# Optimization experiments

Measured on AMD Instinct MI355X. Metric: run time of the kernel, lower is better.

Reference implementation:

```python
"""Hybrid bidirectional encoder trunk: DEPTH sandwich-normalised residual layers.

Each layer:
  h  = RMSNorm_pre(x)
  z  = h @ W_in                      single combined projection, columns partitioned into
                                     [MLA c_q | MLA c_kv | MLA k_rope | dilated q | dilated k | dilated v |
                                      diff q | diff k | diff v | 3 branch gates]
  A  = multi-head latent attention (low-rank q and kv, decoupled shared rotary key), dense, bidirectional
  B  = dilated sliding-window attention, patterns (128,1),(512,4),(2048,16), keys gathered by stride,
       groups combined with weights proportional to their softmax denominators (+ T5 relative bias)
  C  = differential attention (two softmax maps, learned lambda, per-head RMSNorm) (+ T5 relative bias)
  m  = sum_b sigmoid(g_b(h)) * (branch_b @ W_branch_b)   per-channel gated merge
  x  = x + RMSNorm_post(m @ W_out)
  x  = x + RMSNorm_post2(relu(RMSNorm_pre2(x) @ W_up)^2 @ W_down)
Inputs: x (BATCH, SEQ, D_MODEL) float32, positions (BATCH, SEQ) int32, parameters stacked over DEPTH,
one T5 bias table (32, 20) shared by all layers. Output: (BATCH, SEQ, D_MODEL).
"""
import math
import jax, jax.numpy as jnp
from jax import lax
import numpy as np

D_MODEL = 1024
BATCH = 8
SEQ = 4096
DEPTH = 4

MLA_HEADS = 8
MLA_Q_RANK = 256
MLA_KV_RANK = 128
MLA_NOPE = 64
MLA_ROPE = 32
MLA_V = 64
ROPE_BASE = 10000.0
DIL_PATTERNS = ((128, 1), (512, 4), (2048, 16))
DIL_GROUPS = 3
DIL_HEADS = 4
DIL_QK = 64
DIL_V = 128
DIFF_HEADS = 4
DIFF_QK = 64
DIFF_V = 2 * DIFF_QK
REL_BUCKETS = 32
REL_MAX_DIST = 128
DIL_BIAS_COLS = DIL_GROUPS * DIL_HEADS
N_BIAS = DIL_BIAS_COLS + 2 * DIFF_HEADS
N_BRANCH = 3
BRANCH_W = 512
D_FF = 4 * D_MODEL
Q_BLOCK = 128
EPS = 1e-6
NEG = -1e30

COL_SIZES = (
    MLA_Q_RANK, MLA_KV_RANK, MLA_ROPE,
    DIL_GROUPS * DIL_HEADS * DIL_QK, DIL_GROUPS * DIL_HEADS * DIL_QK, DIL_HEADS * DIL_V,
    2 * DIFF_HEADS * DIFF_QK, 2 * DIFF_HEADS * DIFF_QK, DIFF_HEADS * DIFF_V,
    N_BRANCH * D_MODEL,
)
IN_COLS = sum(COL_SIZES)
COL_SPLITS = tuple(int(v) for v in np.cumsum(COL_SIZES)[:-1])


f32 = jnp.float32


def _rmsnorm(x, g):
    x32 = x.astype(f32)
    y = x32 * lax.rsqrt(jnp.mean(x32 * x32, axis=-1, keepdims=True) + EPS)
    return (y * g.astype(f32)).astype(x.dtype)


def _rope(x, pos):
    half = x.shape[-1] // 2
    inv = ROPE_BASE ** (-jnp.arange(half, dtype=f32) / half)
    ang = pos.astype(f32)[:, :, None] * inv
    cos = jnp.cos(ang)[:, :, None, :]
    sin = jnp.sin(ang)[:, :, None, :]
    x32 = x.astype(f32)
    x1, x2 = x32[..., :half], x32[..., half:]
    return jnp.concatenate([x1 * cos - x2 * sin, x2 * cos + x1 * sin], axis=-1).astype(x.dtype)


def _rel_bucket(rel):
    nb = REL_BUCKETS // 2
    max_exact = nb // 2
    ret = jnp.where(rel > 0, nb, 0)
    n = jnp.abs(rel)
    large = max_exact + (jnp.log(jnp.maximum(n, 1).astype(f32) / max_exact)
                         / math.log(REL_MAX_DIST / max_exact) * (nb - max_exact)).astype(jnp.int32)
    large = jnp.minimum(large, nb - 1)
    return ret + jnp.where(n < max_exact, n, large)


def _to_blocks(x):
    b, s = x.shape[:2]
    x = x.reshape((b, s // Q_BLOCK, Q_BLOCK) + x.shape[2:])
    return jnp.moveaxis(x, 1, 0)


def _from_blocks(y):
    y = jnp.moveaxis(y, 0, 1)
    return y.reshape((y.shape[0], y.shape[1] * y.shape[2]) + y.shape[3:])


def _mla(c_q, c_kv, k_r, pos, w_uq, g_q, w_ukv, g_kv):
    q = jnp.einsum('bsr,rhd->bshd', _rmsnorm(c_q, g_q), w_uq)
    kv = jnp.einsum('bsr,rhd->bshd', _rmsnorm(c_kv, g_kv), w_ukv)
    q = jnp.concatenate([q[..., :MLA_NOPE], _rope(q[..., MLA_NOPE:], pos)], axis=-1)
    k_rope = _rope(k_r[:, :, None, :], pos)
    k = jnp.concatenate([kv[..., :MLA_NOPE],
                         jnp.broadcast_to(k_rope, kv.shape[:3] + (MLA_ROPE,))], axis=-1)
    v = kv[..., MLA_NOPE:]
    scale = (MLA_NOPE + MLA_ROPE) ** -0.5

    def block(qb):
        s = jnp.einsum('bqhd,bkhd->bhqk', qb, k).astype(f32) * scale
        p = jax.nn.softmax(s, axis=-1).astype(v.dtype)
        return jnp.einsum('bhqk,bkhd->bqhd', p, v)

    o = _from_blocks(lax.map(block, _to_blocks(q)))
    return o.reshape(o.shape[:2] + (MLA_HEADS * MLA_V,))


def _dilated_group(q, k, v, tab_g, window, dil):
    b, n_seq, h, _ = q.shape
    half = window // (2 * dil)
    bs = half
    L = n_seq // dil
    nblk = -(-L // bs)
    Lp = nblk * bs

    def strided(x, lo, hi):
        x = jnp.swapaxes(x.reshape((b, L, dil) + x.shape[2:]), 1, 2)
        return jnp.pad(x, ((0, 0), (0, 0), (lo, hi), (0, 0), (0, 0)))

    def bands(x):
        xs = strided(x, bs, Lp - L + bs).reshape((b, dil, nblk + 2, bs) + x.shape[2:])
        return jnp.concatenate([xs[:, :, :-2], xs[:, :, 1:-1], xs[:, :, 2:]], axis=3)

    qs = strided(q, 0, Lp - L).reshape((b, dil, nblk, bs) + q.shape[2:])
    kb = bands(k)
    vb = bands(v)
    qi = jnp.arange(bs)[:, None]
    kj = jnp.arange(3 * bs)[None, :] - bs
    rel = kj - qi
    kidx = jnp.arange(nblk)[:, None, None] * bs + kj[None]
    mask = (jnp.abs(rel) <= half)[None] & (kidx >= 0) & (kidx < L)
    bias = jnp.transpose(tab_g.astype(f32)[_rel_bucket(rel * dil)], (2, 0, 1))
    s = jnp.einsum('brnqhd,brnkhd->brnhqk', qs, kb).astype(f32) * (DIL_QK ** -0.5) + bias
    s = jnp.where(mask[None, None, :, None], s, NEG)
    lse = jax.nn.logsumexp(s, axis=-1)
    p = jnp.exp(s - lse[..., None]).astype(v.dtype)
    o = jnp.einsum('brnhqk,brnkhd->brnqhd', p, vb)

    def unstrided(y):
        y = y.reshape((b, dil, Lp) + y.shape[4:])[:, :, :L]
        return jnp.swapaxes(y, 1, 2).reshape((b, n_seq) + y.shape[3:])

    return unstrided(o), unstrided(jnp.swapaxes(lse, 3, 4)[..., None])[..., 0]


def _dilated(q, k, v, bias_tab):
    outs, lses = [], []
    for g in range(DIL_GROUPS):
        window, dil = DIL_PATTERNS[g]
        o, l = _dilated_group(q[:, :, g], k[:, :, g], v,
                              bias_tab[:, g * DIL_HEADS:(g + 1) * DIL_HEADS], window, dil)
        outs.append(o)
        lses.append(l)
    alpha = jax.nn.softmax(jnp.stack(lses, axis=0), axis=0)
    o = jnp.einsum('gbsh,gbshd->bshd', alpha, jnp.stack(outs, axis=0).astype(f32)).astype(v.dtype)
    return o.reshape(o.shape[:2] + (DIL_HEADS * DIL_V,))


def _diff(q, k, v, pos, bias_tab, lq1, lk1, lq2, lk2, g_sub, layer):
    lam_init = 0.8 - 0.6 * math.exp(-0.3 * layer)
    lam = (jnp.exp(jnp.sum(lq1.astype(f32) * lk1.astype(f32)))
           - jnp.exp(jnp.sum(lq2.astype(f32) * lk2.astype(f32))) + lam_init)
    tab = bias_tab[:, DIL_BIAS_COLS:].astype(f32).reshape(REL_BUCKETS, 2, DIFF_HEADS)
    scale = DIFF_QK ** -0.5

    def block(args):
        qb, pb = args
        s = jnp.einsum('bqmhd,bkmhd->bmhqk', qb, k).astype(f32) * scale
        rel = pos[:, None, :] - pb[:, :, None]
        s = s + jnp.transpose(tab[_rel_bucket(rel)], (0, 3, 4, 1, 2))
        p = jax.nn.softmax(s, axis=-1)
        w = (p[:, 0] - lam * p[:, 1]).astype(v.dtype)
        return jnp.einsum('bhqk,bkhd->bqhd', w, v)

    o = _from_blocks(lax.map(block, (_to_blocks(q), _to_blocks(pos))))
    o = (_rmsnorm(o, g_sub).astype(f32) * (1.0 - lam_init)).astype(v.dtype)
    return o.reshape(o.shape[:2] + (DIFF_HEADS * DIFF_V,))


def setup_inputs(seed: int = 0) -> dict:
    key = jax.random.key(seed)
    ks = jax.random.split(key, 24)

    def nrm(k, shape, scale):
        return jax.random.normal(k, shape, dtype=f32) * scale

    def gain(k, shape):
        return 1.0 + 0.05 * jax.random.normal(k, shape, dtype=f32)

    positions = jnp.broadcast_to(jnp.arange(SEQ, dtype=jnp.int32)[None, :], (BATCH, SEQ))
    return {
        'x': nrm(ks[0], (BATCH, SEQ, D_MODEL), 1.0),
        'positions': positions,
        'rel_bias': nrm(ks[1], (REL_BUCKETS, N_BIAS), 0.3),
        'g_mix_pre': gain(ks[2], (DEPTH, D_MODEL)),
        'w_in': nrm(ks[3], (DEPTH, D_MODEL, IN_COLS), D_MODEL ** -0.5),
        'g_q': gain(ks[4], (DEPTH, MLA_Q_RANK)),
        'w_uq': nrm(ks[5], (DEPTH, MLA_Q_RANK, MLA_HEADS, MLA_NOPE + MLA_ROPE), MLA_Q_RANK ** -0.5),
        'g_kv': gain(ks[6], (DEPTH, MLA_KV_RANK)),
        'w_ukv': nrm(ks[7], (DEPTH, MLA_KV_RANK, MLA_HEADS, MLA_NOPE + MLA_V), MLA_KV_RANK ** -0.5),
        'lam_q1': nrm(ks[8], (DEPTH, DIFF_QK), 0.1),
        'lam_k1': nrm(ks[9], (DEPTH, DIFF_QK), 0.1),
        'lam_q2': nrm(ks[10], (DEPTH, DIFF_QK), 0.1),
        'lam_k2': nrm(ks[11], (DEPTH, DIFF_QK), 0.1),
        'g_diff_sub': gain(ks[12], (DEPTH, DIFF_V)),
        'w_branch': nrm(ks[13], (DEPTH, N_BRANCH, BRANCH_W, D_MODEL), BRANCH_W ** -0.5),
        'w_out': nrm(ks[14], (DEPTH, D_MODEL, D_MODEL), D_MODEL ** -0.5),
        'g_mix_post': gain(ks[15], (DEPTH, D_MODEL)),
        'g_mlp_pre': gain(ks[16], (DEPTH, D_MODEL)),
        'w_up': nrm(ks[17], (DEPTH, D_MODEL, D_FF), D_MODEL ** -0.5),
        'w_down': nrm(ks[18], (DEPTH, D_FF, D_MODEL), D_FF ** -0.5),
        'g_mlp_post': gain(ks[19], (DEPTH, D_MODEL)),
    }


def reference(x, positions, rel_bias, g_mix_pre, w_in, g_q, w_uq, g_kv, w_ukv,
              lam_q1, lam_k1, lam_q2, lam_k2, g_diff_sub, w_branch, w_out, g_mix_post,
              g_mlp_pre, w_up, w_down, g_mlp_post):
    b, s, _ = x.shape
    for l in range(DEPTH):
        h = _rmsnorm(x, g_mix_pre[l])
        z = h @ w_in[l]
        (c_q, c_kv, k_r, dq, dk, dv, fq, fk, fv, gz) = jnp.split(z, COL_SPLITS, axis=-1)
        o_a = _mla(c_q, c_kv, k_r, positions, w_uq[l], g_q[l], w_ukv[l], g_kv[l])
        o_b = _dilated(dq.reshape(b, s, DIL_GROUPS, DIL_HEADS, DIL_QK),
                       dk.reshape(b, s, DIL_GROUPS, DIL_HEADS, DIL_QK),
                       dv.reshape(b, s, DIL_HEADS, DIL_V), rel_bias)
        o_c = _diff(fq.reshape(b, s, 2, DIFF_HEADS, DIFF_QK),
                    fk.reshape(b, s, 2, DIFF_HEADS, DIFF_QK),
                    fv.reshape(b, s, DIFF_HEADS, DIFF_V), positions, rel_bias,
                    lam_q1[l], lam_k1[l], lam_q2[l], lam_k2[l], g_diff_sub[l], l)
        gates = jax.nn.sigmoid(gz.astype(f32)).astype(x.dtype).reshape(b, s, N_BRANCH, D_MODEL)
        merged = (gates[:, :, 0] * (o_a @ w_branch[l, 0])
                  + gates[:, :, 1] * (o_b @ w_branch[l, 1])
                  + gates[:, :, 2] * (o_c @ w_branch[l, 2]))
        x = x + _rmsnorm(merged @ w_out[l], g_mix_post[l])
        h2 = _rmsnorm(x, g_mlp_pre[l])
        f = jnp.square(jax.nn.relu(h2 @ w_up[l])) @ w_down[l]
        x = x + _rmsnorm(f, g_mlp_post[l])
    return x
```

## Files before the change

### kernel.hip

```cpp
#include <hip/hip_runtime.h>
#include <hip/hip_cooperative_groups.h>
#include <cstdio>
#include <cstdint>
#include <cmath>
namespace cg = cooperative_groups;

#define LAS __attribute__((address_space(3)))
typedef float f32x2 __attribute__((ext_vector_type(2)));
typedef float f32x16 __attribute__((ext_vector_type(16)));
typedef unsigned u32x2 __attribute__((ext_vector_type(2)));
typedef short s16x4 __attribute__((ext_vector_type(4)));
typedef __bf16 bf16x2_t __attribute__((ext_vector_type(2)));
__device__ __forceinline__ unsigned pk2(float lo, float hi) { f32x2 v = {lo, hi}; bf16x2_t b = __builtin_convertvector(v, bf16x2_t); return __builtin_bit_cast(unsigned, b); }
__device__ __forceinline__ float bflo(unsigned w) { return __uint_as_float(w << 16); }
__device__ __forceinline__ float bfhi(unsigned w) { return __uint_as_float(w & 0xffff0000u); }
__device__ __forceinline__ float wave_sum(float v) {
#pragma unroll
    for (int o = 1; o < 64; o <<= 1) v += __shfl_xor(v, o);
    return v;
}

constexpr int DM = 1024, SEQ = 4096, BATCH = 8, DEPTH = 4, MALL = BATCH * SEQ, CB = 4, MC = CB * SEQ, NCHUNK = 2;
constexpr int NZ = 7168, FF = 4096, INC = 7072;
constexpr float EPS = 1e-6f, LOG2E = 1.4426950408889634f;
// ... 269 lines not shown
    }
};
struct EpiMerge {
    static constexpr bool PERM = true, AFTER_DRAIN = false;
    unsigned char* ws; bf16_t* MG;
    __device__ __forceinline__ void operator()(const f32x4 (&acc)[2][2][4][2], const pg8::Unit& u, int wr, int wc, int fr, int fq) const {
        const bf16_t* G = (const bf16_t*)(ws + WS_G); float* T = (float*)(ws + WS_Y);
        const int b = u.pm >> 6, pml = u.pm & 63, pnl = u.pn & 3;
        const int row0 = pml * 256 + wr * 64 + fr, col0 = pnl * 256 + wc * 32 + 8 * fq;
#pragma unroll
        for (int ai = 0; ai < 2; ++ai)
#pragma unroll
            for (int m = 0; m < 4; ++m) { const int r = row0 + ai * 128 + m * 16;
#pragma unroll
                for (int bj = 0; bj < 2; ++bj) { const int c = col0 + bj * 128;
                    const u32x4 gw = *(const u32x4*)(G + (size_t)r * 3072 + b * 1024 + c);
                    f32x4 g0 = {bflo(gw.x), bfhi(gw.x), bflo(gw.y), bfhi(gw.y)}, g1 = {bflo(gw.z), bfhi(gw.z), bflo(gw.w), bfhi(gw.w)};
                    f32x4 v0 = acc[ai][bj][m][0] * g0, v1 = acc[ai][bj][m][1] * g1;
                    float* tp = T + (size_t)r * 1024 + c;
                    if (b > 0) { v0 += *(const f32x4*)tp; v1 += *(const f32x4*)(tp + 4); }
                    if (b < 2) { *(f32x4*)tp = v0; *(f32x4*)(tp + 4) = v1; }
                    else *(u32x4*)(MG + (size_t)r * 1024 + c) = pack8(v0, v1); }
                asm volatile("" ::: "memory"); }
    }
};
struct EpiF32 {
    static constexpr bool PERM = false, AFTER_DRAIN = false;
    unsigned char* ws;
    __device__ __forceinline__ void operator()(const f32x4 (&acc)[2][2][4][2], const pg8::Unit& u, int wr, int wc, int fr, int fq) const {
        float* Y = (float*)(ws + WS_Y); float* SS = (float*)(ws + WS_SSY);
        const int row0 = u.pm * 256 + wr * 64 + fr, col0 = u.pn * 256 + wc * 32 + 4 * fq;
#pragma unroll
        for (int ai = 0; ai < 2; ++ai)
#pragma unroll
            for (int m = 0; m < 4; ++m) { const int r = row0 + ai * 128 + m * 16; float s = 0.f;
#pragma unroll
                for (int bj = 0; bj < 2; ++bj)
#pragma unroll
                    for (int n = 0; n < 2; ++n) { const f32x4 v = acc[ai][bj][m][n]; s += (v[0] * v[0] + v[1] * v[1]) + (v[2] * v[2] + v[3] * v[3]);
                        *(f32x4*)(Y + (size_t)r * 1024 + col0 + bj * 128 + n * 16) = v; }
                s += __shfl_xor(s, 16); s += __shfl_xor(s, 32);
                if (fq == 0) SS[r * 16 + u.pn * 4 + wc] = s; }
    }
};
struct EpiUp {
    static constexpr bool PERM = true, AFTER_DRAIN = false;
    unsigned char* ws;
    __device__ __forceinline__ void operator()(const f32x4 (&acc)[2][2][4][2], const pg8::Unit& u, int wr, int wc, int fr, int fq) const {
        bf16_t* U = (bf16_t*)(ws + WS_U);
        const int row0 = u.pm * 256 + wr * 64 + fr, col0 = u.pn * 256 + wc * 32 + 8 * fq;
#pragma unroll
        for (int ai = 0; ai < 2; ++ai)
#pragma unroll
            for (int m = 0; m < 4; ++m) { bf16_t* rowp = U + (size_t)(row0 + ai * 128 + m * 16) * FF + col0;
#pragma unroll
                for (int bj = 0; bj < 2; ++bj) { f32x4 v0 = acc[ai][bj][m][0], v1 = acc[ai][bj][m][1];
#pragma unroll
                    for (int e = 0; e < 4; ++e) { const float a = fmaxf(v0[e], 0.f), b = fmaxf(v1[e], 0.f); v0[e] = a * a; v1[e] = b * b; }
                    *(u32x4*)(rowp + bj * 128) = pack8(v0, v1); } }
    }
};
struct MergeOrder {
    int G, c;
    __device__ bool next(int i, pg8::Unit& u) const { const int tile = c + G * (i / 3), b = i % 3; if (tile >= 256) return false; u.pm = b * 64 + (tile >> 2); u.pn = b * 4 + (tile & 3); return true; }
    __device__ __forceinline__ void a_ready(const pg8::Unit&) const {}
    __device__ __forceinline__ void done(const pg8::Unit&) const {}
};

struct AUnit {
    const bf16_t* q; long qs; const bf16_t* k; long ks; const bf16_t* k2; long k2s; const bf16_t* v; long vs;
    bf16_t* o; long os; float* lse; long lses;
    const int* posq; const int* posk; const int* tmm;
    int t0, t1, tq0, dil, bcol;
};
__device__ __forceinline__ int t5_bucket(int rel) {
    const int n = rel < 0 ? -rel : rel;
    const int b = n < 8 ? n : n < 12 ? 8 : n < 16 ? 9 : n < 23 ? 10 : n < 32 ? 11 : n < 46 ? 12 : n < 64 ? 13 : n < 91 ? 14 : 15;
    return b + (rel > 0 ? 16 : 0);
}
__device__ __forceinline__ int crow(int r, int hi) { return (r & 3) + 8 * (r >> 2) + 4 * hi; }
__device__ __forceinline__ int clamp128(int v) { return (v < -128 ? -128 : (v > 128 ? 128 : v)) + 128; }
typedef short v4i16_t __attribute__((ext_vector_type(4)));
__device__ __forceinline__ s16x4 vtr(const LAS unsigned char* p) { return __builtin_bit_cast(s16x4, __builtin_amdgcn_ds_read_tr16_b64_v4i16((LAS v4i16_t*)p)); }
__device__ __forceinline__ float xhalf_max(float m) { auto rr = __builtin_amdgcn_permlane32_swap(__float_as_uint(m), __float_as_uint(m), false, false); return fmaxf(__uint_as_float(rr[0]), __uint_as_float(rr[1])); }
__device__ __forceinline__ float xhalf_sum(float m) { auto rr = __builtin_amdgcn_permlane32_swap(__float_as_uint(m), __float_as_uint(m), false, false); return __uint_as_float(rr[0]) + __uint_as_float(rr[1]); }

template <int MODE>
__device__ __forceinline__ void attn_unit(LAS unsigned char* lds, const AUnit& U, const float* __restrict__ rel_bias) {
    constexpr int DQK = MODE == 0 ? 96 : 64, DV = MODE == 0 ? 64 : 128;
    constexpr int KP = DQK * 2 + 16, VP = MODE == 0 ? 192 : 320;
    constexpr int KCPR = DQK / 8, VCPR = DV / 8, NKC = 64 * KCPR, NVC = 64 * VCPR, NS = DQK / 16, NB = DV / 32;
    constexpr int KBUF = 64 * 208, VBUF = 64 * 320, K_OFF = 0, V_OFF = 2 * KBUF, BT_OFF = V_OFF + 2 * VBUF;
    int tid = threadIdx.x; asm volatile("" : "+v"(tid));
    const int lane = tid & 63, wid = __builtin_amdgcn_readfirstlane(tid >> 6), q = lane & 31, hi = lane >> 5;
    LAS float* btab = (LAS float*)(lds + BT_OFF);
    if (MODE != 0) { for (int i = tid; i < 257; i += 512) btab[i] = LOG2E * rel_bias[t5_bucket(i - 128) * 20 + U.bcol]; }
    const bf16_t* src[3]; int dst[3];
    { const int row = tid >> 3, cc = tid & 7;
      src[0] = U.k + (long)row * U.ks + cc * 8 + (long)U.t0 * 64 * U.ks; dst[0] = K_OFF + row * KP + cc * 16;
      if (MODE == 0) {
          src[1] = U.v + (long)row * U.vs + cc * 8 + (long)U.t0 * 64 * U.vs; dst[1] = V_OFF + row * VP + cc * 16;
          const int r2 = (tid & 255) >> 2, c2 = tid & 3;
          src[2] = U.k2 + (long)r2 * U.k2s + c2 * 8 + (long)U.t0 * 64 * U.k2s; dst[2] = K_OFF + r2 * KP + 128 + c2 * 16;
      } else {
#pragma unroll
          for (int s = 1; s < 3; ++s) { const int c2 = tid + 512 * (s - 1), r2 = c2 >> 4, c3 = c2 & 15;
              src[s] = U.v + (long)r2 * U.vs + c3 * 8 + (long)U.t0 * 64 * U.vs; dst[s] = V_OFF + r2 * VP + c3 * 16; }
      } }
    const long step0 = 64 * U.ks, step1 = MODE == 0 ? 64 * U.vs : 64 * U.vs, step2 = MODE == 0 ? 64 * U.k2s : 64 * U.vs;
    const bool s2ok = MODE != 0 || tid < 256;
    const bf16_t* qrow = U.q + (long)(wid * 32 + q) * U.qs;
    bf16x8 qf[NS];
#pragma unroll
    for (int s = 0; s < NS; ++s) qf[s] = *(const bf16x8*)(qrow + 16 * s + 8 * hi);
    int pq = 0, qmin = 0, qmax = 0;
    if (MODE == 1) { pq = U.posq[wid * 32 + q]; qmin = pq; qmax = pq;
#pragma unroll
        for (int o = 1; o < 32; o <<= 1) { qmin = min(qmin, __shfl_xor(qmin, o)); qmax = max(qmax, __shfl_xor(qmax, o)); } }
    const int tq = U.tq0 + wid * 32 + q;
    const int wt0 = (U.tq0 >> 6) + (wid >> 1) - 1, wt1 = wt0 + 2;
    float m_run = -1e30f, l_run = 0.f;
    f32x16 O[NB];
#pragma unroll
    for (int b = 0; b < NB; ++b)
#pragma unroll
        for (int r = 0; r < 16; ++r) O[b][r] = 0.f;
    u32x4 st[3];
    st[0] = *(const u32x4*)src[0]; st[1] = *(const u32x4*)src[1]; st[2] = *(const u32x4*)src[2]; src[0] += step0; src[1] += step1; src[2] += step2;
    *(LAS u32x4*)(lds + dst[0]) = st[0]; *(LAS u32x4*)(lds + dst[1]) = st[1]; if (s2ok) *(LAS u32x4*)(lds + dst[2]) = st[2];
    __syncthreads();
    for (int t = U.t0; t < U.t1; ++t) {
        const int buf = (t - U.t0) & 1;
        const bool more = t + 1 < U.t1;
        if (more) { st[0] = *(const u32x4*)src[0]; st[1] = *(const u32x4*)src[1]; st[2] = *(const u32x4*)src[2]; src[0] += step0; src[1] += step1; src[2] += step2; }
        if (MODE != 2 || (t >= wt0 && t <= wt1)) {
            const LAS unsigned char* kb = lds + K_OFF + buf * KBUF + q * KP + hi * 16;
            f32x16 p0, p1;
#pragma unroll
            for (int r = 0; r < 16; ++r) { p0[r] = 0.f; p1[r] = 0.f; }
#pragma unroll
            for (int s = 0; s < NS; ++s) {
                const bf16x8 a0 = *(const LAS bf16x8*)(kb + s * 32), a1 = *(const LAS bf16x8*)(kb + 32 * KP + s * 32);
                p0 = __builtin_amdgcn_mfma_f32_32x32x16_bf16(a0, qf[s], p0, 0, 0, 0);
                p1 = __builtin_amdgcn_mfma_f32_32x32x16_bf16(a1, qf[s], p1, 0, 0, 0);
            }
            if (MODE == 1) {
                const int kmin = __builtin_amdgcn_readfirstlane(U.tmm[2 * t]), kmax = __builtin_amdgcn_readfirstlane(U.tmm[2 * t + 1]);
                if (kmin - qmax >= 128) { const float c = btab[256];
#pragma unroll
                    for (int r = 0; r < 16; ++r) { p0[r] += c; p1[r] += c; } }
                else if (kmax - qmin <= -128) { const float c = btab[0];
#pragma unroll
                    for (int r = 0; r < 16; ++r) { p0[r] += c; p1[r] += c; } }
                else { const int pk = U.posk[64 * t + lane];
#pragma unroll
                    for (int r = 0; r < 16; ++r) { const int kv = crow(r, hi); const int a = __shfl(pk, kv), b = __shfl(pk, kv + 32);
                        p0[r] += btab[clamp128(a - pq)]; p1[r] += btab[clamp128(b - pq)]; } }
            }
            if (MODE == 2) {
#pragma unroll
                for (int r = 0; r < 16; ++r) { const int rel0 = 64 * t + crow(r, hi) - tq, rel1 = rel0 + 32;
                    p0[r] = (rel0 >= -64 && rel0 <= 64) ? p0[r] + btab[clamp128(rel0 * U.dil)] : -INFINITY;
                    p1[r] = (rel1 >= -64 && rel1 <= 64) ? p1[r] + btab[clamp128(rel1 * U.dil)] : -INFINITY; }
            }
            float mx = fmaxf(p0[0], p1[0]);
#pragma unroll
            for (int r = 1; r < 16; ++r) mx = fmaxf(mx, fmaxf(p0[r], p1[r]));
            mx = xhalf_max(mx);
            const float m_new = fmaxf(m_run, mx), alpha = __builtin_amdgcn_exp2f(m_run - m_new);
            m_run = m_new;
            float ls = 0.f;
#pragma unroll
            for (int r = 0; r < 16; ++r) { p0[r] = __builtin_amdgcn_exp2f(p0[r] - m_new); p1[r] = __builtin_amdgcn_exp2f(p1[r] - m_new); ls += p0[r] + p1[r]; }
            l_run = l_run * alpha + ls;
#pragma unroll
            for (int b = 0; b < NB; ++b)
#pragma unroll
                for (int r = 0; r < 16; ++r) O[b][r] *= alpha;
            bf16x8 pw[4];
            { u32x4 w;
              w.x = pk2(p0[0], p0[1]); w.y = pk2(p0[2], p0[3]); w.z = pk2(p0[4], p0[5]); w.w = pk2(p0[6], p0[7]); pw[0] = __builtin_bit_cast(bf16x8, w);
              w.x = pk2(p0[8], p0[9]); w.y = pk2(p0[10], p0[11]); w.z = pk2(p0[12], p0[13]); w.w = pk2(p0[14], p0[15]); pw[1] = __builtin_bit_cast(bf16x8, w);
              w.x = pk2(p1[0], p1[1]); w.y = pk2(p1[2], p1[3]); w.z = pk2(p1[4], p1[5]); w.w = pk2(p1[6], p1[7]); pw[2] = __builtin_bit_cast(bf16x8, w);
              w.x = pk2(p1[8], p1[9]); w.y = pk2(p1[10], p1[11]); w.z = pk2(p1[12], p1[13]); w.w = pk2(p1[14], p1[15]); pw[3] = __builtin_bit_cast(bf16x8, w); }
            const LAS unsigned char* vb = lds + V_OFF + buf * VBUF + (4 * hi + ((lane & 15) >> 2)) * VP + ((lane >> 4) & 1) * 32 + (lane & 3) * 8;
#pragma unroll
            for (int b = 0; b < NB; ++b)
#pragma unroll
                for (int ks = 0; ks < 4; ++ks) {
                    const s16x4 lo = vtr(vb + ks * 16 * VP + b * 64), hh = vtr(vb + (ks * 16 + 8) * VP + b * 64);
                    const bf16x8 vf = {lo[0], lo[1], lo[2], lo[3], hh[0], hh[1], hh[2], hh[3]};
                    O[b] = __builtin_amdgcn_mfma_f32_32x32x16_bf16(vf, pw[ks], O[b], 0, 0, 0);
                }
        }
        if (more) { const int kb1 = (buf ^ 1) * KBUF, vb1 = (buf ^ 1) * VBUF;
            *(LAS u32x4*)(lds + dst[0] + kb1) = st[0]; *(LAS u32x4*)(lds + dst[1] + vb1) = st[1];
            if (s2ok) *(LAS u32x4*)(lds + dst[2] + (MODE == 0 ? kb1 : vb1)) = st[2]; }
        __syncthreads();
    }
    const float l_tot = xhalf_sum(l_run), inv = 1.f / l_tot;
    bf16_t* orow = U.o + (long)(wid * 32 + q) * U.os;
#pragma unroll
    for (int b = 0; b < NB; ++b)
#pragma unroll
        for (int g4 = 0; g4 < 4; ++g4) { u32x2 w; w.x = pk2(O[b][4 * g4] * inv, O[b][4 * g4 + 1] * inv); w.y = pk2(O[b][4 * g4 + 2] * inv, O[b][4 * g4 + 3] * inv);
            *(u32x2*)(orow + 32 * b + 8 * g4 + 4 * hi) = w; }
    if (MODE == 2) { if (hi == 0) U.lse[(long)(wid * 32 + q) * U.lses] = m_run + log2f(l_tot); }
}

struct Params { const float* in[21]; float* out; unsigned char* ws; double inv[16]; float lam_init[4]; int ph_lo, ph_hi; };
enum { I_X = 0, I_POS, I_RELB, I_GMIXPRE, I_WIN, I_GQ, I_WUQ, I_GKV, I_WUKV, I_LQ1, I_LK1, I_LQ2, I_LK2, I_GDIFF, I_WBR, I_WOUT, I_GMIXPOST, I_GMLPPRE, I_WUP, I_WDN, I_GMLPPOST };
constexpr int LDS_BYTES = 147456;

__device__ __forceinline__ void transpose_item(const float* __restrict__ W, int ldw, int srccol0, bool inter, const float* __restrict__ kscale, bf16_t* WT, int K, int drow0, int k0, LAS float* scr, int lane) {
    const int c = lane & 31, sc = inter ? ((c & 1) * 16 + (c >> 1)) : c;
#pragma unroll 8
    for (int i = 0; i < 32; ++i) { const int kk = 2 * i + (lane >> 5); float v = 0.f;
        if (srccol0 >= 0) { v = W[(size_t)(k0 + kk) * ldw + srccol0 + sc]; if (kscale) v *= kscale[k0 + kk]; }
        scr[kk * 33 + c] = v; }
    asm volatile("s_waitcnt lgkmcnt(0)" ::: "memory");
    const int ch = lane & 7;
#pragma unroll
    for (int j = 0; j < 4; ++j) { const int n = (lane >> 3) + 8 * j; const LAS float* s = scr + (8 * ch) * 33 + n;
        u32x4 o; o.x = pk2(s[0 * 33], s[1 * 33]); o.y = pk2(s[2 * 33], s[3 * 33]); o.z = pk2(s[4 * 33], s[5 * 33]); o.w = pk2(s[6 * 33], s[7 * 33]);
        *(u32x4*)(WT + (size_t)(drow0 + n) * K + k0 + 8 * ch) = o; }
    asm volatile("s_waitcnt lgkmcnt(0)" ::: "memory");
}
__device__ __forceinline__ void convert_layer(const Params& p, int l, LAS unsigned char* lds, int gw, int NGW, int wave, int lane) {
    LAS float* scr = (LAS float*)(lds + wave * 16384);
    unsigned char* ws = p.ws;
    constexpr int I_IN = 16 * 224, I_UQ = 4 * 24, I_UKV = 2 * 32, I_BR = 3 * 8 * 32, I_OUT = 16 * 32, I_UP = 16 * 128, I_DN = 64 * 32;
    constexpr int NIT = I_IN + I_UQ + I_UKV + I_BR + I_OUT + I_UP + I_DN;
    for (int it = gw; it < NIT; it += NGW) {
        int r = it;
        if (r < I_IN) { const int kb = r / 224, nb = r % 224, n = nb * 32; int sc; bool inter = false;
            if (n < 3072) sc = 4000 + n; else if (n < 3328) sc = n - 3072; else if (n < 3456) sc = 256 + (n - 3328); else if (n < 3488) { sc = 384; inter = true; } else if (n < 3584) sc = -1; else sc = n - 3168;
            transpose_item(p.in[I_WIN] + (size_t)l * DM * INC, INC, sc, inter, nullptr, (bf16_t*)(ws + WS_WIN), DM, n, kb * 64, scr, lane); continue; }
        r -= I_IN;
        if (r < I_UQ) { const int kb = r / 24, nb = r % 24;
            transpose_item(p.in[I_WUQ] + (size_t)l * 256 * 768, 768, nb * 32, (nb % 3) == 2, p.in[I_GQ] + l * 256, (bf16_t*)(ws + WS_WUQ), 256, nb * 32, kb * 64, scr, lane); continue; }
        r -= I_UQ;
        if (r < I_UKV) { const int kb = r / 32, nb = r % 32;
            transpose_item(p.in[I_WUKV] + (size_t)l * 128 * 1024, 1024, nb * 32, false, p.in[I_GKV] + l * 128, (bf16_t*)(ws + WS_WUKV), 128, nb * 32, kb * 64, scr, lane); continue; }
        r -= I_UKV;
        if (r < I_BR) { const int b = r / 256, r2 = r % 256, kb = r2 / 32, nb = r2 % 32;
            transpose_item(p.in[I_WBR] + ((size_t)l * 3 + b) * 512 * 1024, 1024, nb * 32, false, nullptr, (bf16_t*)(ws + WS_WBR), 512, b * 1024 + nb * 32, kb * 64, scr, lane); continue; }
        r -= I_BR;
        if (r < I_OUT) { const int kb = r / 32, nb = r % 32;
            transpose_item(p.in[I_WOUT] + (size_t)l * DM * DM, DM, nb * 32, false, nullptr, (bf16_t*)(ws + WS_WOUT), DM, nb * 32, kb * 64, scr, lane); continue; }
        r -= I_OUT;
        if (r < I_UP) { const int kb = r / 128, nb = r % 128;
            transpose_item(p.in[I_WUP] + (size_t)l * DM * FF, FF, nb * 32, false, nullptr, (bf16_t*)(ws + WS_WUP), DM, nb * 32, kb * 64, scr, lane); continue; }
        r -= I_UP;
        { const int kb = r / 32, nb = r % 32;
            transpose_item(p.in[I_WDN] + (size_t)l * FF * DM, DM, nb * 32, false, nullptr, (bf16_t*)(ws + WS_WDN), FF, nb * 32, kb * 64, scr, lane); }
    }
}
__device__ __forceinline__ void norm_row(const float* xsrc, float* xdst, const float* y, const float* ssy, const float* gpost, const float* gpre, bf16_t* xn, int lane) {
    f32x4 v[4];
#pragma unroll
    for (int j = 0; j < 4; ++j) v[j] = *(const f32x4*)(xsrc + 4 * lane + 256 * j);
    if (y) {
        float s = 0.f;
#pragma unroll
        for (int k = 0; k < 16; ++k) s += ssy[k];
        const float rs = 1.f / sqrtf(s * (1.f / 1024.f) + EPS);
#pragma unroll
        for (int j = 0; j < 4; ++j) { const f32x4 yy = *(const f32x4*)(y + 4 * lane + 256 * j), g = *(const f32x4*)(gpost + 4 * lane + 256 * j);
            v[j] += yy * rs * g; *(f32x4*)(xdst + 4 * lane + 256 * j) = v[j]; }
    }
    if (xn) {
        float s2 = 0.f;
#pragma unroll
        for (int j = 0; j < 4; ++j) s2 += (v[j][0] * v[j][0] + v[j][1] * v[j][1]) + (v[j][2] * v[j][2] + v[j][3] * v[j][3]);
        const float rs = 1.f / sqrtf(wave_sum(s2) * (1.f / 1024.f) + EPS);
#pragma unroll
        for (int j = 0; j < 4; ++j) { const f32x4 g = *(const f32x4*)(gpre + 4 * lane + 256 * j); const f32x4 o = v[j] * rs * g;
            u32x2 w; w.x = pk2(o[0], o[1]); w.y = pk2(o[2], o[3]); *(u32x2*)(xn + 4 * lane + 256 * j) = w; }
    }
}

__global__ void __launch_bounds__(512, 2) fwd_megakernel(Params p) {
    extern __shared__ __attribute__((aligned(16))) unsigned char lds_raw[];
    LAS unsigned char* lds = (LAS unsigned char*)lds_raw;
    cg::grid_group grid = cg::this_grid();
    for (int ph = p.ph_lo; ph < p.ph_hi; ++ph) {
    int tid = threadIdx.x; asm volatile("" : "+v"(tid) :: "memory");
    const int lane = tid & 63, wave = __builtin_amdgcn_readfirstlane(tid >> 6);
    const int G = gridDim.x, gw = blockIdx.x * 8 + wave, NGW = G * 8;
    unsigned char* ws = p.ws;
    const int* pos = (const int*)p.in[I_POS];

    if (ph == 0) {
        convert_layer(p, 0, lds, gw, NGW, wave, lane);
        float* rope = (float*)(ws + WS_ROPE);
        for (int i = blockIdx.x * 512 + tid; i < MALL * 16; i += G * 512) { const int tok = i >> 4, f = i & 15;
            const double rev = (double)pos[tok] * p.inv[f] * 0.15915494309189535; const float fr = (float)(rev - floor(rev));
            rope[tok * 32 + f] = __builtin_amdgcn_cosf(fr); rope[tok * 32 + 16 + f] = __builtin_amdgcn_sinf(fr); }
        int* tmm = (int*)(ws + WS_TMM);
        for (int i = gw; i < BATCH * 64; i += NGW) { int v = pos[i * 64 + lane], mn = v, mx = v;
#pragma unroll
            for (int o = 1; o < 64; o <<= 1) { mn = min(mn, __shfl_xor(mn, o)); mx = max(mx, __shfl_xor(mx, o)); }
            if (lane == 0) { tmm[2 * i] = mn; tmm[2 * i + 1] = mx; } }
        for (int r = gw; r < MALL; r += NGW)
            norm_row(p.in[I_X] + (size_t)r * DM, nullptr, nullptr, nullptr, nullptr, p.in[I_GMIXPRE], (bf16_t*)(ws + WS_XN) + (size_t)r * DM, lane);
    } else {
            const int pq_ = ph - 1, l = pq_ / 20, c = (pq_ / 10) & 1, kind = pq_ % 10;
            bf16_t* XN = (bf16_t*)(ws + WS_XN) + (size_t)c * MC * DM;
            const int tok0 = c * MC;
            const float* rope = (const float*)(ws + WS_ROPE);
            if (kind == 0) {
                pg8::Gemm g{XN, (const bf16_t*)(ws + WS_WIN), MC, NZ, DM, DM, DM}; pg8::StaticOrder S; S.init(MC, NZ, G, (int)blockIdx.x);
                EpiZ E{ws, rope, tok0};
                pg8::gemm_phase<EpiZ, pg8::StaticOrder, true, true>(lds, g, S, E);
            }
            else if (kind == 1) {
                { pg8::Gemm g{(const bf16_t*)(ws + WS_CQ), (const bf16_t*)(ws + WS_WUQ), MC, 768, 256, 256, 256}; pg8::StaticOrder S; S.init(MC, 768, G, (int)blockIdx.x);
                  EpiUpQ E{ws, rope, tok0}; pg8::gemm_phase<EpiUpQ, pg8::StaticOrder, true, true>(lds, g, S, E); }
                { pg8::Gemm g{(const bf16_t*)(ws + WS_CKV), (const bf16_t*)(ws + WS_WUKV), MC, 1024, 128, 128, 128}; pg8::StaticOrder S; S.init(MC, 1024, G, (int)blockIdx.x);
                  EpiUpKV E{ws}; pg8::gemm_phase<EpiUpKV, pg8::StaticOrder, true, true>(lds, g, S, E); }
            }
            else if (kind == 2) {
                const float* relb = p.in[I_RELB];
                for (int u = blockIdx.x; u < 1792; u += G) {
                    AUnit U{};
                    if (u < 512) {
                        const int qb = u & 15, h = (u >> 4) & 3, m = (u >> 6) & 1, b = u >> 7; const long row0 = (long)b * SEQ;
                        U.q = (const bf16_t*)(ws + WS_FQ) + (row0 + 256 * qb) * 512 + (m * 4 + h) * 64; U.qs = 512;
                        U.k = (const bf16_t*)(ws + WS_FK) + row0 * 512 + (m * 4 + h) * 64; U.ks = 512; U.k2 = U.k; U.k2s = 0;
                        U.v = (const bf16_t*)(ws + WS_FV) + row0 * 512 + h * 128; U.vs = 512;
                        U.o = XN + ((long)m * MC + row0 + 256 * qb) * 512 + h * 128; U.os = 512;
                        U.posq = pos + tok0 + row0 + 256 * qb; U.posk = pos + tok0 + row0; U.tmm = (const int*)(ws + WS_TMM) + (c * CB + b) * 128;
                        U.t0 = 0; U.t1 = 64; U.bcol = 12 + m * 4 + h;
                        attn_unit<1>(lds, U, relb);
                    } else if (u < 1024) {
                        const int v = u - 512, qb = v & 15, h = (v >> 4) & 7, b = v >> 7; const long row0 = (long)b * SEQ;
                        U.q = (const bf16_t*)(ws + WS_Q) + (row0 + 256 * qb) * 768 + h * 96; U.qs = 768;
                        U.k = (const bf16_t*)(ws + WS_KV) + row0 * 1024 + h * 128; U.ks = 1024;
                        U.k2 = (const bf16_t*)(ws + WS_KR) + row0 * 32; U.k2s = 32;
                        U.v = (const bf16_t*)(ws + WS_KV) + row0 * 1024 + h * 128 + 64; U.vs = 1024;
                        U.o = (bf16_t*)(ws + WS_OA) + (row0 + 256 * qb) * 512 + h * 64; U.os = 512;
                        U.t0 = 0; U.t1 = 64;
                        attn_unit<0>(lds, U, relb);
                    } else {
                        const int v = u - 1024, u16 = v & 15, g = (v >> 4) % 3, bh = (v >> 4) / 3, h = bh & 3, b = bh >> 2;
                        const int dil = g == 0 ? 1 : (g == 1 ? 4 : 16), L = SEQ / dil, nblk = L / 256, rr = u16 / nblk, nb = u16 % nblk;
                        const long base = (long)b * SEQ + rr, qrow0 = base + (long)256 * nb * dil;
                        U.q = (const bf16_t*)(ws + WS_DQ) + qrow0 * 768 + (g * 4 + h) * 64; U.qs = 768L * dil;
                        U.k = (const bf16_t*)(ws + WS_DK) + base * 768 + (g * 4 + h) * 64; U.ks = 768L * dil; U.k2 = U.k; U.k2s = 0;
                        U.v = (const bf16_t*)(ws + WS_DV) + base * 512 + h * 128; U.vs = 512L * dil;
                        U.o = (bf16_t*)(ws + WS_PB) + ((long)g * MC + qrow0) * 512 + h * 128; U.os = 512L * dil;
                        U.lse = (float*)(ws + WS_LSE) + ((long)g * MC + qrow0) * 4 + h; U.lses = 4L * dil;
                        U.t0 = max(0, 4 * nb - 1); U.t1 = min(L / 64, 4 * nb + 5); U.tq0 = 256 * nb; U.dil = dil; U.bcol = g * 4 + h;
                        attn_unit<2>(lds, U, relb);
                    }
                }
            }
            else if (kind == 3) {
                const float a1 = wave_sum(p.in[I_LQ1][l * 64 + lane] * p.in[I_LK1][l * 64 + lane]), a2 = wave_sum(p.in[I_LQ2][l * 64 + lane] * p.in[I_LK2][l * 64 + lane]);
                const float lam_init = p.lam_init[l], lam = expf(a1) - expf(a2) + lam_init, osc = 1.f - lam_init;
                const bf16_t* PB = (const bf16_t*)(ws + WS_PB); const float* LSE = (const float*)(ws + WS_LSE);
                bf16_t* OB = (bf16_t*)(ws + WS_OA) + (size_t)MC * 512; bf16_t* OC = OB + (size_t)MC * 512;
                const float* gs = p.in[I_GDIFF] + l * 128 + (lane & 15) * 8;
                const f32x4 gs0 = *(const f32x4*)gs, gs1 = *(const f32x4*)(gs + 4);
                for (int r = gw; r < MC; r += NGW) {
                    const int h = lane >> 4;
                    const float l0 = LSE[(size_t)r * 4 + h], l1 = LSE[((size_t)MC + r) * 4 + h], l2 = LSE[((size_t)2 * MC + r) * 4 + h];
                    const float mx = fmaxf(l0, fmaxf(l1, l2));
                    float w0 = __builtin_amdgcn_exp2f(l0 - mx), w1 = __builtin_amdgcn_exp2f(l1 - mx), w2 = __builtin_amdgcn_exp2f(l2 - mx);
                    const float wi = 1.f / (w0 + w1 + w2); w0 *= wi; w1 *= wi; w2 *= wi;
                    const u32x4 x0 = *(const u32x4*)(PB + (size_t)r * 512 + lane * 8), x1 = *(const u32x4*)(PB + ((size_t)MC + r) * 512 + lane * 8), x2 = *(const u32x4*)(PB + ((size_t)2 * MC + r) * 512 + lane * 8);
                    u32x4 ob;
#pragma unroll
                    for (int e = 0; e < 4; ++e) ob[e] = pk2(w0 * bflo(x0[e]) + w1 * bflo(x1[e]) + w2 * bflo(x2[e]), w0 * bfhi(x0[e]) + w1 * bfhi(x1[e]) + w2 * bfhi(x2[e]));
                    *(u32x4*)(OB + (size_t)r * 512 + lane * 8) = ob;
                    const u32x4 c0 = *(const u32x4*)(XN + (size_t)r * 512 + lane * 8), c1 = *(const u32x4*)(XN + ((size_t)MC + r) * 512 + lane * 8);
                    float d[8]; float ss = 0.f;
#pragma unroll
                    for (int e = 0; e < 4; ++e) { d[2 * e] = bflo(c0[e]) - lam * bflo(c1[e]); d[2 * e + 1] = bfhi(c0[e]) - lam * bfhi(c1[e]); ss += d[2 * e] * d[2 * e] + d[2 * e + 1] * d[2 * e + 1]; }
                    ss += __shfl_xor(ss, 1); ss += __shfl_xor(ss, 2); ss += __shfl_xor(ss, 4); ss += __shfl_xor(ss, 8);
                    const float rs = osc / sqrtf(ss * (1.f / 128.f) + EPS);
                    u32x4 oc; oc.x = pk2(d[0] * rs * gs0[0], d[1] * rs * gs0[1]); oc.y = pk2(d[2] * rs * gs0[2], d[3] * rs * gs0[3]); oc.z = pk2(d[4] * rs * gs1[0], d[5] * rs * gs1[1]); oc.w = pk2(d[6] * rs * gs1[2], d[7] * rs * gs1[3]);
                    *(u32x4*)(OC + (size_t)r * 512 + lane * 8) = oc;
                }
            }
            else if (kind == 4) {
                pg8::Gemm g{(const bf16_t*)(ws + WS_OA), (const bf16_t*)(ws + WS_WBR), 3 * MC, 3 * DM, 512, 512, 512}; MergeOrder S{G, (int)blockIdx.x};
                EpiMerge E{ws, XN}; pg8::gemm_phase<EpiMerge, MergeOrder, true, true>(lds, g, S, E);
            }
            else if (kind == 5) {
                pg8::Gemm g{XN, (const bf16_t*)(ws + WS_WOUT), MC, DM, DM, DM, DM}; pg8::StaticOrder S; S.init(MC, DM, G, (int)blockIdx.x);
                EpiF32 E{ws}; pg8::gemm_phase<EpiF32, pg8::StaticOrder, true, true>(lds, g, S, E);
            }
            else if (kind == 6) {
                const float* xsrc = (l == 0 ? p.in[I_X] : p.out) + (size_t)tok0 * DM; float* xdst = p.out + (size_t)tok0 * DM;
                for (int r = gw; r < MC; r += NGW)
                    norm_row(xsrc + (size_t)r * DM, xdst + (size_t)r * DM, (const float*)(ws + WS_Y) + (size_t)r * DM, (const float*)(ws + WS_SSY) + r * 16, p.in[I_GMIXPOST] + l * DM, p.in[I_GMLPPRE] + l * DM, XN + (size_t)r * DM, lane);
            }
            else if (kind == 7) {
                pg8::Gemm g{XN, (const bf16_t*)(ws + WS_WUP), MC, FF, DM, DM, DM}; pg8::StaticOrder S; S.init(MC, FF, G, (int)blockIdx.x);
                EpiUp E{ws}; pg8::gemm_phase<EpiUp, pg8::StaticOrder, true, true>(lds, g, S, E);
            }
            else if (kind == 8) {
                pg8::Gemm g{(const bf16_t*)(ws + WS_U), (const bf16_t*)(ws + WS_WDN), MC, DM, FF, FF, FF}; pg8::StaticOrder S; S.init(MC, DM, G, (int)blockIdx.x);
                EpiF32 E{ws}; pg8::gemm_phase<EpiF32, pg8::StaticOrder, true, true>(lds, g, S, E);
            }
            else if (kind == 9) {
                float* xdst = p.out + (size_t)tok0 * DM; const bool lastl = l == DEPTH - 1;
                for (int r = gw; r < MC; r += NGW)
                    norm_row(xdst + (size_t)r * DM, xdst + (size_t)r * DM, (const float*)(ws + WS_Y) + (size_t)r * DM, (const float*)(ws + WS_SSY) + r * 16, p.in[I_GMLPPOST] + l * DM,
                             lastl ? nullptr : p.in[I_GMIXPRE] + (l + 1) * DM, lastl ? nullptr : XN + (size_t)r * DM, lane);
                if (c == NCHUNK - 1 && !lastl) { __syncthreads(); convert_layer(p, l + 1, lds, gw, NGW, wave, lane); }
            }
    }
    if (ph + 1 < p.ph_hi) grid.sync();
    }
}

constexpr int N_PHASES = 1 + DEPTH * NCHUNK * 10;
extern "C" void kernel_launch(void* const* d_in, const int* in_sizes, int n_in, void* d_out, int out_size, void* d_ws, size_t ws_size, hipStream_t stream) {
    static int grid = 0;
    if (grid == 0) {
        if (n_in != 21 || out_size != MALL * DM || ws_size < WS_END) { fprintf(stderr, "kernel_launch: unexpected shapes (n_in %d out %d ws %zu)\n", n_in, out_size, ws_size); grid = -1; return; }
        int dev = 0, cus = 0, per_cu = 0;
        (void)hipGetDevice(&dev); (void)hipDeviceGetAttribute(&cus, hipDeviceAttributeMultiprocessorCount, dev);
        (void)hipFuncSetAttribute((const void*)fwd_megakernel, hipFuncAttributeMaxDynamicSharedMemorySize, LDS_BYTES);
        (void)hipOccupancyMaxActiveBlocksPerMultiprocessor(&per_cu, (const void*)fwd_megakernel, 512, LDS_BYTES);
        if (per_cu < 1) per_cu = 1;
        grid = cus * per_cu;
    }
    if (grid < 0) return;
    Params p{};
    for (int i = 0; i < 21; ++i) p.in[i] = (const float*)d_in[i];
    p.out = (float*)d_out; p.ws = (unsigned char*)d_ws;
    for (int i = 0; i < 16; ++i) p.inv[i] = pow(10000.0, -(double)i / 16.0);
    for (int l = 0; l < 4; ++l) p.lam_init[l] = (float)(0.8 - 0.6 * exp(-0.3 * (double)l));
    p.ph_lo = 0; p.ph_hi = N_PHASES;
    void* args[] = {&p};
    hipError_t e = hipLaunchCooperativeKernel((const void*)fwd_megakernel, dim3(grid), dim3(512), args, LDS_BYTES, stream);
    if (e != hipSuccess) fprintf(stderr, "cooperative launch failed: %s (grid %d)\n", hipGetErrorString(e), grid);
}
```

Baseline: 13.47 ms.

## Replace grid.sync with hierarchical XCD barrier and lazily rescale attention softmax

Replaces the cooperative-groups grid.sync between phases with a custom two-level barrier. Blocks first synchronise per XCD through atomic counters in the workspace, then a single representative per XCD joins a top-level barrier. The attention inner loop now uses a reference-max scheme: it folds the negative running max into the MFMA accumulator init and only rescales O and l when the new max exceeds the reference by a threshold. It also uses v_max3 reductions and prefetches V transposed fragments ahead of the PV MFMAs. The goals are lower barrier latency across the many phases and fewer rescale multiplies and LDS stalls per tile. The cost is extra workspace and LDS state, timeout and spin logic, and some risk of overflow in the lazy-rescale softmax.

New measurement: 11.05 ms. 18.0% less time.

```diff
diff --git a/kernel.hip b/kernel.hip
--- a/kernel.hip
+++ b/kernel.hip
@@ -375,6 +375,7 @@
 __device__ __forceinline__ int clamp128(int v) { return (v < -128 ? -128 : (v > 128 ? 128 : v)) + 128; }
 typedef short v4i16_t __attribute__((ext_vector_type(4)));
 __device__ __forceinline__ s16x4 vtr(const LAS unsigned char* p) { return __builtin_bit_cast(s16x4, __builtin_amdgcn_ds_read_tr16_b64_v4i16((LAS v4i16_t*)p)); }
+__device__ __forceinline__ float max3f(float a, float b, float c) { float r; asm("v_max3_f32 %0, %1, %2, %3" : "=v"(r) : "v"(a), "v"(b), "v"(c)); return r; }
 __device__ __forceinline__ float xhalf_max(float m) { auto rr = __builtin_amdgcn_permlane32_swap(__float_as_uint(m), __float_as_uint(m), false, false); return fmaxf(__uint_as_float(rr[0]), __uint_as_float(rr[1])); }
 __device__ __forceinline__ float xhalf_sum(float m) { auto rr = __builtin_amdgcn_permlane32_swap(__float_as_uint(m), __float_as_uint(m), false, false); return __uint_as_float(rr[0]) + __uint_as_float(rr[1]); }
 
@@ -412,7 +413,11 @@
         for (int o = 1; o < 32; o <<= 1) { qmin = min(qmin, __shfl_xor(qmin, o)); qmax = max(qmax, __shfl_xor(qmax, o)); } }
     const int tq = U.tq0 + wid * 32 + q;
     const int wt0 = (U.tq0 >> 6) + (wid >> 1) - 1, wt1 = wt0 + 2;
-    float m_run = -1e30f, l_run = 0.f;
+    constexpr float THR = 8.f;
+    float m_ref = 0.f, l_run = 0.f; bool first = true;
+    f32x16 negm;
+#pragma unroll
+    for (int r = 0; r < 16; ++r) negm[r] = 0.f;
     f32x16 O[NB];
 #pragma unroll
     for (int b = 0; b < NB; ++b)
@@ -429,14 +434,20 @@
         if (MODE != 2 || (t >= wt0 && t <= wt1)) {
             const LAS unsigned char* kb = lds + K_OFF + buf * KBUF + q * KP + hi * 16;
             f32x16 p0, p1;
-#pragma unroll
-            for (int r = 0; r < 16; ++r) { p0[r] = 0.f; p1[r] = 0.f; }
-#pragma unroll
-            for (int s = 0; s < NS; ++s) {
-                const bf16x8 a0 = *(const LAS bf16x8*)(kb + s * 32), a1 = *(const LAS bf16x8*)(kb + 32 * KP + s * 32);
-                p0 = __builtin_amdgcn_mfma_f32_32x32x16_bf16(a0, qf[s], p0, 0, 0, 0);
-                p1 = __builtin_amdgcn_mfma_f32_32x32x16_bf16(a1, qf[s], p1, 0, 0, 0);
-            }
+            { bf16x8 ka[NS], kc[NS];
+#pragma unroll
+              for (int s = 0; s < NS; ++s) { ka[s] = *(const LAS bf16x8*)(kb + s * 32); kc[s] = *(const LAS bf16x8*)(kb + 32 * KP + s * 32); }
+              p0 = __builtin_amdgcn_mfma_f32_32x32x16_bf16(ka[0], qf[0], negm, 0, 0, 0);
+              p1 = __builtin_amdgcn_mfma_f32_32x32x16_bf16(kc[0], qf[0], negm, 0, 0, 0);
+#pragma unroll
+              for (int s = 1; s < NS; ++s) {
+                p0 = __builtin_amdgcn_mfma_f32_32x32x16_bf16(ka[s], qf[s], p0, 0, 0, 0);
+                p1 = __builtin_amdgcn_mfma_f32_32x32x16_bf16(kc[s], qf[s], p1, 0, 0, 0); } }
+            if (MODE == 0) asm volatile("s_nop 15\n\ts_nop 7" : "+v"(p0), "+v"(p1));
+            const LAS unsigned char* vb = lds + V_OFF + buf * VBUF + (4 * hi + ((lane & 15) >> 2)) * VP + ((lane >> 4) & 1) * 32 + (lane & 3) * 8;
+            s16x4 vlo[NB], vhi[NB];
+#pragma unroll
+            for (int b = 0; b < NB; ++b) { vlo[b] = vtr(vb + b * 64); vhi[b] = vtr(vb + 8 * VP + b * 64); }
             if (MODE == 1) {
                 const int kmin = __builtin_amdgcn_readfirstlane(U.tmm[2 * t]), kmax = __builtin_amdgcn_readfirstlane(U.tmm[2 * t + 1]);
                 if (kmin - qmax >= 128) { const float c = btab[256];
@@ -453,44 +464,60 @@
             if (MODE == 2) {
 #pragma unroll
                 for (int r = 0; r < 16; ++r) { const int rel0 = 64 * t + crow(r, hi) - tq, rel1 = rel0 + 32;
-                    p0[r] = (rel0 >= -64 && rel0 <= 64) ? p0[r] + btab[clamp128(rel0 * U.dil)] : -INFINITY;
-                    p1[r] = (rel1 >= -64 && rel1 <= 64) ? p1[r] + btab[clamp128(rel1 * U.dil)] : -INFINITY; }
-            }
-            float mx = fmaxf(p0[0], p1[0]);
-#pragma unroll
-            for (int r = 1; r < 16; ++r) mx = fmaxf(mx, fmaxf(p0[r], p1[r]));
-            mx = xhalf_max(mx);
-            const float m_new = fmaxf(m_run, mx), alpha = __builtin_amdgcn_exp2f(m_run - m_new);
-            m_run = m_new;
-            float ls = 0.f;
-#pragma unroll
-            for (int r = 0; r < 16; ++r) { p0[r] = __builtin_amdgcn_exp2f(p0[r] - m_new); p1[r] = __builtin_amdgcn_exp2f(p1[r] - m_new); ls += p0[r] + p1[r]; }
-            l_run = l_run * alpha + ls;
-#pragma unroll
-            for (int b = 0; b < NB; ++b)
-#pragma unroll
-                for (int r = 0; r < 16; ++r) O[b][r] *= alpha;
+                    const float b0 = btab[clamp128(rel0 * U.dil)], b1 = btab[clamp128(rel1 * U.dil)];
+                    p0[r] = (rel0 >= -64 && rel0 <= 64) ? p0[r] + b0 : -INFINITY;
+                    p1[r] = (rel1 >= -64 && rel1 <= 64) ? p1[r] + b1 : -INFINITY; }
+            }
+            float mx;
+            { float a = max3f(p0[0], p0[1], p1[0]), b = max3f(p0[2], p0[3], p1[1]); a = max3f(a, p1[2], p1[3]);
+#pragma unroll
+              for (int r = 4; r < 16; r += 4) { a = max3f(a, p0[r], p0[r + 1]); b = max3f(b, p0[r + 2], p0[r + 3]); a = max3f(a, p1[r], p1[r + 1]); b = max3f(b, p1[r + 2], p1[r + 3]); }
+              mx = xhalf_max(fmaxf(a, b)); }
+            if (first || __any(mx > THR)) {
+                float dl = first ? (mx > -1e30f ? mx : 0.f) : fmaxf(mx, 0.f);
+                first = false;
+                m_ref += dl;
+#pragma unroll
+                for (int r = 0; r < 16; ++r) { p0[r] -= dl; p1[r] -= dl; negm[r] = -m_ref; }
+                const float f = __builtin_amdgcn_exp2f(-dl);
+                l_run *= f;
+#pragma unroll
+                for (int b = 0; b < NB; ++b)
+#pragma unroll
+                    for (int r = 0; r < 16; ++r) O[b][r] *= f;
+            }
+            float ls0 = 0.f, ls1 = 0.f;
+#pragma unroll
+            for (int r = 0; r < 16; ++r) { p0[r] = __builtin_amdgcn_exp2f(p0[r]); p1[r] = __builtin_amdgcn_exp2f(p1[r]); }
+#pragma unroll
+            for (int r = 0; r < 16; r += 4) { ls0 += p0[r]; ls1 += p1[r]; ls0 += p0[r + 1]; ls1 += p1[r + 1]; ls0 += p0[r + 2]; ls1 += p1[r + 2]; ls0 += p0[r + 3]; ls1 += p1[r + 3]; asm volatile("" : "+v"(ls0), "+v"(ls1)); }
+            l_run += ls0 + ls1;
             bf16x8 pw[4];
             { u32x4 w;
               w.x = pk2(p0[0], p0[1]); w.y = pk2(p0[2], p0[3]); w.z = pk2(p0[4], p0[5]); w.w = pk2(p0[6], p0[7]); pw[0] = __builtin_bit_cast(bf16x8, w);
               w.x = pk2(p0[8], p0[9]); w.y = pk2(p0[10], p0[11]); w.z = pk2(p0[12], p0[13]); w.w = pk2(p0[14], p0[15]); pw[1] = __builtin_bit_cast(bf16x8, w);
               w.x = pk2(p1[0], p1[1]); w.y = pk2(p1[2], p1[3]); w.z = pk2(p1[4], p1[5]); w.w = pk2(p1[6], p1[7]); pw[2] = __builtin_bit_cast(bf16x8, w);
               w.x = pk2(p1[8], p1[9]); w.y = pk2(p1[10], p1[11]); w.z = pk2(p1[12], p1[13]); w.w = pk2(p1[14], p1[15]); pw[3] = __builtin_bit_cast(bf16x8, w); }
-            const LAS unsigned char* vb = lds + V_OFF + buf * VBUF + (4 * hi + ((lane & 15) >> 2)) * VP + ((lane >> 4) & 1) * 32 + (lane & 3) * 8;
-#pragma unroll
-            for (int b = 0; b < NB; ++b)
-#pragma unroll
-                for (int ks = 0; ks < 4; ++ks) {
-                    const s16x4 lo = vtr(vb + ks * 16 * VP + b * 64), hh = vtr(vb + (ks * 16 + 8) * VP + b * 64);
-                    const bf16x8 vf = {lo[0], lo[1], lo[2], lo[3], hh[0], hh[1], hh[2], hh[3]};
-                    O[b] = __builtin_amdgcn_mfma_f32_32x32x16_bf16(vf, pw[ks], O[b], 0, 0, 0);
-                }
+#pragma unroll
+            for (int ks = 0; ks < 4; ++ks) {
+                s16x4 nlo[NB], nhi[NB];
+                if (ks < 3) {
+#pragma unroll
+                    for (int b = 0; b < NB; ++b) { nlo[b] = vtr(vb + (ks + 1) * 16 * VP + b * 64); nhi[b] = vtr(vb + ((ks + 1) * 16 + 8) * VP + b * 64); } }
+#pragma unroll
+                for (int b = 0; b < NB; ++b) { const bf16x8 vf = {vlo[b][0], vlo[b][1], vlo[b][2], vlo[b][3], vhi[b][0], vhi[b][1], vhi[b][2], vhi[b][3]};
+                    O[b] = __builtin_amdgcn_mfma_f32_32x32x16_bf16(vf, pw[ks], O[b], 0, 0, 0); }
+                if (ks < 3) {
+#pragma unroll
+                    for (int b = 0; b < NB; ++b) { vlo[b] = nlo[b]; vhi[b] = nhi[b]; } }
+            }
         }
         if (more) { const int kb1 = (buf ^ 1) * KBUF, vb1 = (buf ^ 1) * VBUF;
             *(LAS u32x4*)(lds + dst[0] + kb1) = st[0]; *(LAS u32x4*)(lds + dst[1] + vb1) = st[1];
             if (s2ok) *(LAS u32x4*)(lds + dst[2] + (MODE == 0 ? kb1 : vb1)) = st[2]; }
         __syncthreads();
     }
+    const float m_run = m_ref;
     const float l_tot = xhalf_sum(l_run), inv = 1.f / l_tot;
     bf16_t* orow = U.o + (long)(wid * 32 + q) * U.os;
 #pragma unroll
@@ -573,10 +600,84 @@
     }
 }
 
+
+typedef unsigned v4u __attribute__((ext_vector_type(4)));
+#define XB_TMO      128
+#define XB_XCNT(j)  (256  + 64 * (j))
+#define XB_XSUB(j)  (1280 + 64 * (j))
+#define XB_XGEN(j)  (2304 + 64 * (j))
+#define XB_TOP      3328
+#define XB_TOPGEN   3392
+#define XCD_BAR_WORDS 3456
+#define XB_SPIN_CAP (1u << 18)
+
+__device__ __forceinline__ unsigned xb_ld(unsigned* p)              { return __hip_atomic_load(p, __ATOMIC_RELAXED, __HIP_MEMORY_SCOPE_AGENT); }
+__device__ __forceinline__ unsigned xb_add(unsigned* p, unsigned v) { return __hip_atomic_fetch_add(p, v, __ATOMIC_RELAXED, __HIP_MEMORY_SCOPE_AGENT); }
+__device__ __forceinline__ unsigned xb_xcc_id() { return (unsigned)__builtin_amdgcn_s_getreg((3 << 11) | 20) & 0xFu; }
+#define XB_SPIN(cond, bar) do { unsigned _sp = 0; while (cond) { __builtin_amdgcn_s_sleep(1); \
+    if ((++_sp & 255u) == 0u) { if (xb_ld(&(bar)[XB_TMO])) break; if (_sp > XB_SPIN_CAP) { atomicAdd(&(bar)[XB_TMO], 1u); break; } } } } while (0)
+
+struct XcdBarrier {
+    unsigned* bar; unsigned x;
+    volatile LAS unsigned* st;
+};
+
+__device__ __forceinline__ XcdBarrier xcd_barrier_post(unsigned* bar, volatile LAS unsigned* st) {
+    XcdBarrier b; b.bar = bar; b.x = xb_xcc_id(); b.st = st;
+    if (threadIdx.x == 0) (void)xb_add(&bar[XB_XCNT(b.x)], 1u);
+    return b;
+}
+__device__ __forceinline__ void xcd_barrier_complete(unsigned* bar, unsigned x, unsigned& nloc, unsigned& nx) {
+    const unsigned G = gridDim.x * gridDim.y * gridDim.z;
+    unsigned sum, cnt, mine, sp = 0u;
+    for (;;) {
+        sum = 0u; cnt = 0u; mine = 0u;
+#pragma unroll
+        for (unsigned j = 0; j < 16; ++j) { const unsigned c = xb_ld(&bar[XB_XCNT(j)]); sum += c; cnt += (c > 0u) ? 1u : 0u; mine = (j == x) ? c : mine; }
+        if (sum == G) break;
+        __builtin_amdgcn_s_sleep(1);
+        if ((++sp & 255u) == 0u) { if (xb_ld(&bar[XB_TMO])) break; if (sp > XB_SPIN_CAP) { atomicAdd(&bar[XB_TMO], 1u); break; } }
+    }
+    nloc = mine > 0u ? mine : 1u; nx = cnt > 0u ? cnt : 1u;
+}
+
+__device__ __forceinline__ void xcd_barrier(const XcdBarrier& b) {
+    asm volatile("s_waitcnt vmcnt(0)" ::: "memory");
+    __syncthreads();
+    if (threadIdx.x == 0) {
+        unsigned* bar = b.bar;
+        __builtin_amdgcn_s_waitcnt(0);
+        unsigned nloc = b.st[0], nx = b.st[1];
+        if (nloc == 0u) { xcd_barrier_complete(bar, b.x, nloc, nx); b.st[0] = nloc; b.st[1] = nx; }
+        const unsigned old = xb_add(&bar[XB_XSUB(b.x)], 1u);
+        const unsigned gen = old / nloc;
+        if (old + 1u == (gen + 1u) * nloc) {
+            __builtin_amdgcn_fence(__ATOMIC_RELEASE, "agent");
+            asm volatile("s_waitcnt vmcnt(0)" ::: "memory");
+            const unsigned og = xb_add(&bar[XB_TOP], 1u);
+            const unsigned tg = og / nx;
+            if (og + 1u == (tg + 1u) * nx) xb_add(&bar[XB_TOPGEN], 1u);
+            else XB_SPIN(xb_ld(&bar[XB_TOPGEN]) == tg, bar);
+            __builtin_amdgcn_fence(__ATOMIC_ACQUIRE, "agent");
+            xb_add(&bar[XB_XGEN(b.x)], 1u);
+            asm volatile("s_waitcnt vmcnt(0)" ::: "memory");
+        } else {
+            XB_SPIN(xb_ld(&bar[XB_XGEN(b.x)]) == gen, bar);
+            __builtin_amdgcn_fence(__ATOMIC_ACQUIRE, "agent");
+            asm volatile("s_waitcnt vmcnt(0)" ::: "memory");
+        }
+    }
+    __syncthreads();
+}
+
 __global__ void __launch_bounds__(512, 2) fwd_megakernel(Params p) {
     extern __shared__ __attribute__((aligned(16))) unsigned char lds_raw[];
     LAS unsigned char* lds = (LAS unsigned char*)lds_raw;
     cg::grid_group grid = cg::this_grid();
+    volatile LAS unsigned* xst = (volatile LAS unsigned*)(lds + 131072 + 64);
+    if (threadIdx.x < 2) xst[threadIdx.x] = 0u;
+    __syncthreads();
+    XcdBarrier xbar; xbar.bar = (unsigned*)p.ws; xbar.x = 0; xbar.st = xst;
     for (int ph = p.ph_lo; ph < p.ph_hi; ++ph) {
     int tid = threadIdx.x; asm volatile("" : "+v"(tid) :: "memory");
     const int lane = tid & 63, wave = __builtin_amdgcn_readfirstlane(tid >> 6);
@@ -585,6 +686,7 @@
     const int* pos = (const int*)p.in[I_POS];
 
     if (ph == 0) {
+        if (blockIdx.x == 0) for (int i = tid; i < 4096; i += 512) __hip_atomic_store((unsigned*)p.ws + i, 0u, __ATOMIC_RELAXED, __HIP_MEMORY_SCOPE_AGENT);
         convert_layer(p, 0, lds, gw, NGW, wave, lane);
         float* rope = (float*)(ws + WS_ROPE);
         for (int i = blockIdx.x * 512 + tid; i < MALL * 16; i += G * 512) { const int tok = i >> 4, f = i & 15;
@@ -706,7 +808,10 @@
                 if (c == NCHUNK - 1 && !lastl) { __syncthreads(); convert_layer(p, l + 1, lds, gw, NGW, wave, lane); }
             }
     }
-    if (ph + 1 < p.ph_hi) grid.sync();
+    if (ph + 1 < p.ph_hi) {
+        if (ph == 0) { grid.sync(); xbar = xcd_barrier_post((unsigned*)p.ws, xst); }
+        else xcd_barrier(xbar);
+    }
     }
 }
 
```
